# Kernel optimization log

Hardware: AMD Instinct MI355X
Metric: run time of the kernel (lower is better)

Reference implementation:

```python
import math
import jax, jax.numpy as jnp
from jax import lax

D_MODEL = 1024
BATCH = 8
SEQ = 4096
DEPTH = 2

HEAD_DIM = 64
ROPE_THETA = 500000.0
ROPE_FRAC = 4
QBLK = 128
EPS = 1e-6

DIFF_HEADS = 4
DIFF_DC = HEAD_DIM // 2
DIFF_DV = HEAD_DIM
MLSTM_HEADS = 4
MLSTM_DQK = HEAD_DIM
MLSTM_DV = HEAD_DIM
MLSTM_CHUNK = 64
CONV_W = 4
SB_HEADS = 4
SB_D = HEAD_DIM
DSA_HEADS = 4
DSA_D = HEAD_DIM
IDX_HEADS = 8
IDX_D = 32
DSA_TOPK_MAX = 256
N_BRANCH = 4
BRANCH_W = 4 * HEAD_DIM
D_FF = 2816

IN_COLS = (
    ("diff_q", DIFF_HEADS * 2 * DIFF_DC),
    ("diff_k", DIFF_HEADS * 2 * DIFF_DC),
    ("diff_v", DIFF_HEADS * DIFF_DV),
    ("ml_qk", 2 * MLSTM_HEADS * MLSTM_DQK),
    ("ml_v", MLSTM_HEADS * MLSTM_DV),
    ("ml_i", MLSTM_HEADS),
    ("ml_f", MLSTM_HEADS),
    ("ml_o", MLSTM_HEADS * MLSTM_DV),
    ("sb_q", SB_HEADS * SB_D),
    ("sb_k", SB_HEADS * SB_D),
    ("sb_v", SB_HEADS * SB_D),
    ("dsa_q", DSA_HEADS * DSA_D),
    ("dsa_k", DSA_D),
    ("dsa_v", DSA_D),
    ("idx_q", IDX_HEADS * IDX_D),
    ("idx_k", IDX_D),
    ("idx_w", IDX_HEADS),
    ("gates", N_BRANCH * D_MODEL),
)
N_IN = sum(w for _, w in IN_COLS)


def rmsnorm(x, g):
    xf = x.astype(jnp.float32)
    y = xf * lax.rsqrt(jnp.mean(xf * xf, axis=-1, keepdims=True) + EPS)
    return (y * g.astype(jnp.float32)).astype(x.dtype)


def rope(x, pos, rot_dim):
    half = rot_dim // 2
    inv = ROPE_THETA ** (-jnp.arange(half, dtype=jnp.float32) / half)
    ang = pos.astype(jnp.float32)[..., None] * inv
    ang = ang.reshape(ang.shape[:2] + (1,) * (x.ndim - 3) + (half,))
    cos, sin = jnp.cos(ang).astype(x.dtype), jnp.sin(ang).astype(x.dtype)
    x1, x2, rest = x[..., :half], x[..., half:rot_dim], x[..., rot_dim:]
    return jnp.concatenate([x1 * cos - x2 * sin, x1 * sin + x2 * cos, rest], axis=-1)


def split_cols(z):
    out, off = {}, 0
    for name, w in IN_COLS:
        out[name] = z[..., off:off + w]
        off += w
    return out


def causal_mask(q0, q1, strict):
    qpos = jnp.arange(q0, q1)[:, None]
    kpos = jnp.arange(q1)[None, :]
    return (kpos < qpos) if strict else (kpos <= qpos)


def sweep(block_fn, seq):
    return jnp.concatenate([block_fn(q0, q0 + QBLK) for q0 in range(0, seq, QBLK)], axis=1)


def swiglu(h, w_gu, w_down):
    g, u = jnp.split(h @ w_gu, 2, axis=-1)
    return (jax.nn.silu(g) * u) @ w_down


def causal_conv(x, w, b):
    y = lax.conv_general_dilated(x, w[:, None, :].astype(x.dtype), window_strides=(1,),
                                 padding=[(CONV_W - 1, 0)],
                                 dimension_numbers=("NWC", "WIO", "NWC"),
                                 feature_group_count=x.shape[-1])
    return y + b


def diff_attention(c, pos, qk_g, lam_p, head_g, layer_idx):
    B, S, _ = c["diff_q"].shape
    q = c["diff_q"].reshape(B, S, DIFF_HEADS, 2, DIFF_DC)
    k = c["diff_k"].reshape(B, S, DIFF_HEADS, 2, DIFF_DC)
    v = c["diff_v"].reshape(B, S, DIFF_HEADS, DIFF_DV)
    q = rope(rmsnorm(q, qk_g[0]), pos, DIFF_DC // ROPE_FRAC)
    k = rope(rmsnorm(k, qk_g[1]), pos, DIFF_DC // ROPE_FRAC)
    lam_init = 0.8 - 0.6 * math.exp(-0.3 * layer_idx)
    lp = lam_p.astype(jnp.float32)
    lam = jnp.exp(jnp.sum(lp[0] * lp[1])) - jnp.exp(jnp.sum(lp[2] * lp[3])) + lam_init
    scale = DIFF_DC ** -0.5

    def block(q0, q1):
        s = jnp.einsum("bqhcd,bkhcd->bhcqk", q[:, q0:q1], k[:, :q1]).astype(jnp.float32) * scale
        p = jax.nn.softmax(jnp.where(causal_mask(q0, q1, False), s, -jnp.inf), axis=-1)
        a = p[:, :, 0] - lam * p[:, :, 1]
        return jnp.einsum("bhqk,bkhd->bqhd", a.astype(v.dtype), v[:, :q1])

    o = rmsnorm(sweep(block, S), head_g) * (1.0 - lam_init)
    return o.reshape(B, S, DIFF_HEADS * DIFF_DV)


def mlstm_chunkwise(q, k, v, ig, lf):
    B, S, H, DK = q.shape
    DV = v.shape[-1]
    L = MLSTM_CHUNK
    NC = S // L

    def chunks(a):
        a = a.reshape((B, NC, L, H) + a.shape[3:])
        return jnp.moveaxis(a, (1, 3), (0, 2))

    tri = jnp.tril(jnp.ones((L, L), dtype=bool))

    def step(carry, inp):
        C, n, m = carry
        qb, kb, vb, ib, fb = inp
        b = jnp.cumsum(fb, axis=-1)
        dl = jnp.where(tri, b[..., :, None] - b[..., None, :] + ib[..., None, :], -jnp.inf)
        inter = b + m[..., None]
        mt = jnp.maximum(inter, jnp.max(dl, axis=-1))
        dw = jnp.exp(dl - mt[..., None])
        iw = jnp.exp(inter - mt)
        s = jnp.einsum("bhtd,bhsd->bhts", qb, kb) * dw
        num = iw[..., None] * jnp.einsum("bhtd,bhde->bhte", qb, C) + jnp.einsum("bhts,bhse->bhte", s, vb)
        den = iw * jnp.einsum("bhtd,bhd->bht", qb, n) + jnp.sum(s, axis=-1)
        h = num / jnp.maximum(jnp.abs(den), jnp.exp(-mt))[..., None]
        bl = b[..., -1]
        g = bl[..., None] - b + ib
        m_new = jnp.maximum(bl + m, jnp.max(g, axis=-1))
        decay = jnp.exp(bl + m - m_new)
        wk = jnp.exp(g - m_new[..., None])
        C = decay[..., None, None] * C + jnp.einsum("bhs,bhsd,bhse->bhde", wk, kb, vb)
        n = decay[..., None] * n + jnp.einsum("bhs,bhsd->bhd", wk, kb)
        return (C, n, m_new), h

    f32 = jnp.float32
    init = (jnp.zeros((B, H, DK, DV), f32), jnp.zeros((B, H, DK), f32), jnp.zeros((B, H), f32))
    _, hs = lax.scan(step, init, (chunks(q.astype(f32)), chunks(k.astype(f32)), chunks(v.astype(f32)),
                                  chunks(ig), chunks(lf)))
    return jnp.moveaxis(hs, (0, 2), (1, 3)).reshape(B, S, H, DV)


def mlstm(c, conv_w, conv_b, gate_b, head_g):
    B, S, _ = c["ml_v"].shape
    qk = jax.nn.silu(causal_conv(c["ml_qk"], conv_w, conv_b))
    q, k = jnp.split(qk, 2, axis=-1)
    q = q.reshape(B, S, MLSTM_HEADS, MLSTM_DQK) * (MLSTM_DQK ** -0.5)
    k = k.reshape(B, S, MLSTM_HEADS, MLSTM_DQK)
    v = c["ml_v"].reshape(B, S, MLSTM_HEADS, MLSTM_DV)
    gb = gate_b.astype(jnp.float32)
    ig = c["ml_i"].astype(jnp.float32) + gb[0]
    lf = jax.nn.log_sigmoid(c["ml_f"].astype(jnp.float32) + gb[1])
    h = mlstm_chunkwise(q, k, v, ig, lf).astype(c["ml_v"].dtype)
    o = jax.nn.sigmoid(c["ml_o"]).reshape(B, S, MLSTM_HEADS, MLSTM_DV)
    return (o * rmsnorm(h, head_g)).reshape(B, S, MLSTM_HEADS * MLSTM_DV)


def stick_breaking(c):
    B, S, _ = c["sb_q"].shape
    q = c["sb_q"].reshape(B, S, SB_HEADS, SB_D)
    k = c["sb_k"].reshape(B, S, SB_HEADS, SB_D)
    v = c["sb_v"].reshape(B, S, SB_HEADS, SB_D)
    scale = SB_D ** -0.5

    def block(q0, q1):
        z = jnp.einsum("bqhd,bkhd->bhqk", q[:, q0:q1], k[:, :q1]).astype(jnp.float32) * scale
        mask = causal_mask(q0, q1, True)
        log_1m = jnp.where(mask, jax.nn.log_sigmoid(-z), 0.0)
        after = lax.cumsum(log_1m, axis=3, reverse=True) - log_1m
        a = jnp.where(mask, jnp.exp(jax.nn.log_sigmoid(z) + after), 0.0)
        return jnp.einsum("bhqk,bkhd->bqhd", a.astype(v.dtype), v[:, :q1])

    return sweep(block, S).reshape(B, S, SB_HEADS * SB_D)


def dsa(c, pos, qk_g):
    B, S, _ = c["dsa_q"].shape
    q = rope(rmsnorm(c["dsa_q"].reshape(B, S, DSA_HEADS, DSA_D), qk_g[0]), pos, DSA_D // ROPE_FRAC)
    k = rope(rmsnorm(c["dsa_k"], qk_g[1]), pos, DSA_D // ROPE_FRAC)
    v = c["dsa_v"]
    qi = rope(c["idx_q"].reshape(B, S, IDX_HEADS, IDX_D), pos, IDX_D // ROPE_FRAC)
    ki = rope(c["idx_k"], pos, IDX_D // ROPE_FRAC)
    wi = c["idx_w"]
    topk = min(DSA_TOPK_MAX, S // 4)
    scale = DSA_D ** -0.5
    gather = jax.vmap(lambda a, i: a[i])

    def block(q0, q1):
        qpos = jnp.arange(q0, q1)
        r = jax.nn.relu(jnp.einsum("bqhd,bkd->bqhk", qi[:, q0:q1], ki[:, :q1]).astype(jnp.float32))
        score = jnp.einsum("bqh,bqhk->bqk", wi[:, q0:q1].astype(jnp.float32), r)
        score = jnp.where(jnp.arange(q1)[None, None, :] <= qpos[None, :, None], score, -jnp.inf)
        _, sel = lax.top_k(score, min(topk, q1))
        valid = sel <= qpos[None, :, None]
        ks, vs = gather(k, sel), gather(v, sel)
        s = jnp.einsum("bqhd,bqnd->bhqn", q[:, q0:q1], ks).astype(jnp.float32) * scale
        p = jax.nn.softmax(jnp.where(valid[:, None], s, -jnp.inf), axis=-1)
        return jnp.einsum("bhqn,bqnd->bqhd", p.astype(v.dtype), vs)

    return sweep(block, S).reshape(B, S, DSA_HEADS * DSA_D)


def setup_inputs(seed: int = 0) -> dict:
    key = jax.random.key(seed)
    ks = jax.random.split(key, 24)
    nrm = lambda k, shape, s: jax.random.normal(k, shape, jnp.float32) * s
    gain = lambda k, shape: 1.0 + 0.01 * jax.random.normal(k, shape, jnp.float32)
    ml_w = 2 * MLSTM_HEADS * MLSTM_DQK
    i_bias = nrm(ks[10], (DEPTH, MLSTM_HEADS), 0.1)
    f_bias = jnp.linspace(3.0, 6.0, MLSTM_HEADS)[None, :] + nrm(ks[11], (DEPTH, MLSTM_HEADS), 0.1)
    positions = (jnp.arange(SEQ, dtype=jnp.int32)[None, :]
                 + jax.random.randint(ks[1], (BATCH, 1), 0, 1024, dtype=jnp.int32))
    return {
        "x": nrm(ks[0], (BATCH, SEQ, D_MODEL), 1.0),
        "positions": positions,
        "ffn1_norm": gain(ks[2], (DEPTH, D_MODEL)),
        "ffn1_w_gu": nrm(ks[3], (DEPTH, D_MODEL, 2 * D_FF), D_MODEL ** -0.5),
        "ffn1_w_down": nrm(ks[4], (DEPTH, D_FF, D_MODEL), D_FF ** -0.5),
        "mix_norm": gain(ks[5], (DEPTH, D_MODEL)),
        "w_in": nrm(ks[6], (DEPTH, D_MODEL, N_IN), D_MODEL ** -0.5),
        "diff_qk_norm": gain(ks[7], (DEPTH, 2, DIFF_DC)),
        "diff_lambda": nrm(ks[8], (DEPTH, 4, DIFF_DC), 0.1),
        "diff_head_norm": gain(ks[9], (DEPTH, DIFF_DV)),
        "ml_conv_w": nrm(ks[12], (DEPTH, CONV_W, ml_w), CONV_W ** -0.5),
        "ml_conv_b": nrm(ks[13], (DEPTH, ml_w), 0.01),
        "ml_gate_bias": jnp.stack([i_bias, f_bias], axis=1),
        "ml_head_norm": gain(ks[14], (DEPTH, MLSTM_DV)),
        "dsa_qk_norm": gain(ks[15], (DEPTH, 2, DSA_D)),
        "w_branch": nrm(ks[16], (DEPTH, N_BRANCH, BRANCH_W, D_MODEL), BRANCH_W ** -0.5),
        "w_out": nrm(ks[17], (DEPTH, D_MODEL, D_MODEL), D_MODEL ** -0.5),
        "ffn2_norm": gain(ks[18], (DEPTH, D_MODEL)),
        "ffn2_w_gu": nrm(ks[19], (DEPTH, D_MODEL, 2 * D_FF), D_MODEL ** -0.5),
        "ffn2_w_down": nrm(ks[20], (DEPTH, D_FF, D_MODEL), D_FF ** -0.5),
    }


def reference(x, positions, ffn1_norm, ffn1_w_gu, ffn1_w_down, mix_norm, w_in, diff_qk_norm,
              diff_lambda, diff_head_norm, ml_conv_w, ml_conv_b, ml_gate_bias, ml_head_norm,
              dsa_qk_norm, w_branch, w_out, ffn2_norm, ffn2_w_gu, ffn2_w_down):
    B, S, _ = x.shape
    for l in range(DEPTH):
        x = x + 0.5 * swiglu(rmsnorm(x, ffn1_norm[l]), ffn1_w_gu[l], ffn1_w_down[l])
        h = rmsnorm(x, mix_norm[l])
        c = split_cols(h @ w_in[l])
# ... rest of the reference not shown
```

## Files before the change

### kernel.hip

```cpp
#include <hip/hip_runtime.h>
#include <hip/hip_cooperative_groups.h>
#include <cstdio>
#include <cstdint>
namespace cg = cooperative_groups;
#ifndef PROBE_DUP
#define PROBE_DUP 0
#endif
namespace pg8 {
#define PG8_LAS __attribute__((address_space(3)))
typedef unsigned short bf16_t;
typedef short bf16x8 __attribute__((ext_vector_type(8)));
typedef float f32x4 __attribute__((ext_vector_type(4)));
typedef unsigned u32x4 __attribute__((ext_vector_type(4)));
constexpr int BM = 256, BK = 64, HALF = 128, HTB = HALF * BK * 2  , STAGE_BYTES = 8 * HTB, NXCD = 8, WGM = 8;

__host__ __device__ __forceinline__ int lds_byte(int r, int c) { const int st = (r >> 4) * 2 + (c >> 5), rr = r & 15, cc = c & 31, ob = rr * 64 + cc * 2; return st * 1024 + (ob ^ (((ob >> 9) & 1) << 5)); }
__host__ __device__ __forceinline__ void stage_rc(int b, int& R, int& C) { const int st = b / 1024, sb = b % 1024, swz = sb ^ (((sb >> 9) & 1) << 5); R = (st >> 1) * 16 + swz / 64; C = (st & 1) * 32 + (swz % 64) / 2; }
__host__ __device__ __forceinline__ int perm32(int rho) { const int n = rho >> 4, i = rho & 15; return 8 * (i >> 2) + 4 * n + (i & 3); }

struct Unit { int pm, pn; };
struct Gemm { const bf16_t* A; const bf16_t* Bt; int M, N, K; };

struct StaticOrder {
    int nM, nN, nwg, G, c;
// ... 637 lines not shown
    ss += __shfl_xor(ss, 2);
    const float rr = (1.f - lam_init) / sqrtf(ss * (1.f / 64.f) + EPS);
    if (c == 0) {
        const float* hg = p.diff_head_norm + l * 64 + dvh * 32; u32x4* dst = (u32x4*)(O0 + tok * 256 + h * 64 + dvh * 32);
#pragma unroll
        for (int i = 0; i < 4; ++i) { u32x4 w; w.x = pk2(o[8 * i] * rr * hg[8 * i], o[8 * i + 1] * rr * hg[8 * i + 1]); w.y = pk2(o[8 * i + 2] * rr * hg[8 * i + 2], o[8 * i + 3] * rr * hg[8 * i + 3]);
            w.z = pk2(o[8 * i + 4] * rr * hg[8 * i + 4], o[8 * i + 5] * rr * hg[8 * i + 5]); w.w = pk2(o[8 * i + 6] * rr * hg[8 * i + 6], o[8 * i + 7] * rr * hg[8 * i + 7]); dst[i] = w; }
    }
    __syncthreads();
}

__device__ __forceinline__ unsigned pkbf(float lo, float hi) { unsigned r; asm("v_cvt_pk_bf16_f32 %0, %1, %2" : "=v"(r) : "v"(lo), "v"(hi)); return r; }
__device__ __forceinline__ void diffm_item(const Params& p, int l, int bh, int qb, LAS unsigned char* lds, int wv) {
    const int tid = tid_fresh(wv), lane = tid & 63, half = lane >> 5, r32 = lane & 31, b = bh >> 2, h = bh & 3;
    const bf16* Z = (const bf16*)(p.ws + WS_BIG); bf16* O0 = (bf16*)(p.ws + WS_O);
    LAS bf16* Ks = (LAS bf16*)lds; LAS bf16* Vt = Ks + 64 * 72;
    const float* lp = p.diff_lambda + l * 128; float s01 = 0.f, s23 = 0.f, gqm = 0.f, gkm = 0.f;
#pragma unroll 2
    for (int i = 0; i < 32; ++i) { s01 = fmaf(lp[i], lp[32 + i], s01); s23 = fmaf(lp[64 + i], lp[96 + i], s23);
        gqm = fmaxf(gqm, fabsf(p.diff_qk_norm[l * 64 + i])); gkm = fmaxf(gkm, fabsf(p.diff_qk_norm[l * 64 + 32 + i])); }
    const float lam_init = 0.8f - 0.6f * __expf(-0.3f * (float)l); const float lam = __expf(s01) - __expf(s23) + lam_init;
    const float coff = 5.65685424949238f * gqm * gkm;
    const int qw = qb * 256 + 32 * wv;
    const size_t tokb = (size_t)b * SEQ;
    s16x8 qf[2][2];
    { const bf16* qp = Z + (tokb + qw + r32) * ZP + h * 64 + half * 8;
#pragma unroll
      for (int c = 0; c < 2; ++c)
#pragma unroll
          for (int s = 0; s < 2; ++s) qf[c][s] = *(const s16x8*)(qp + c * 32 + 16 * s); }
    f32x16 oacc[2][2];
#pragma unroll
    for (int c = 0; c < 2; ++c)
#pragma unroll
        for (int db = 0; db < 2; ++db)
#pragma unroll
            for (int r = 0; r < 16; ++r) oacc[c][db][r] = 0.f;
    float ls0 = 0.f, ls1 = 0.f;
    const int nt = (qb + 1) * 4;
    const int kkey = tid >> 3, kch = tid & 7, vkey = tid & 63, vdc = tid >> 6;
    const bf16* kgp = Z + (tokb + kkey) * ZP + 256 + h * 64 + kch * 8;
    const bf16* vgp = Z + (tokb + vkey) * ZP + 512 + h * 64 + vdc * 8;
    u32x4 kreg = *(const u32x4*)kgp, vreg = *(const u32x4*)vgp;
#pragma unroll 1
    for (int t = 0; t < nt; ++t) {
        __syncthreads();
        *(LAS u32x4*)(Ks + kkey * 72 + kch * 8) = kreg;
        { LAS bf16* vd = Vt + (vdc * 8) * 72 + vkey;
          vd[0] = (bf16)(vreg.x & 0xffffu); vd[72] = (bf16)(vreg.x >> 16); vd[144] = (bf16)(vreg.y & 0xffffu); vd[216] = (bf16)(vreg.y >> 16);
          vd[288] = (bf16)(vreg.z & 0xffffu); vd[360] = (bf16)(vreg.z >> 16); vd[432] = (bf16)(vreg.w & 0xffffu); vd[504] = (bf16)(vreg.w >> 16); }
        __syncthreads();
        if (t + 1 < nt) { kreg = *(const u32x4*)(kgp + (size_t)(t + 1) * 64 * ZP); vreg = *(const u32x4*)(vgp + (size_t)(t + 1) * 64 * ZP); }
        const int k0 = t * 64;
#pragma unroll 1
        for (int sub = 0; sub < 2; ++sub) {
            const int kb = k0 + 32 * sub;
            if (kb <= qw + 31) {
                f32x16 s0, s1;
#pragma unroll
                for (int r = 0; r < 16; ++r) { s0[r] = 0.f; s1[r] = 0.f; }
                const LAS bf16* kr = Ks + (32 * sub + r32) * 72 + 8 * half;
#pragma unroll
                for (int s = 0; s < 2; ++s) {
                    const s16x8 a0 = *(const LAS s16x8*)(kr + 16 * s), a1 = *(const LAS s16x8*)(kr + 32 + 16 * s);
                    s0 = __builtin_amdgcn_mfma_f32_32x32x16_bf16(a0, qf[0][s], s0, 0, 0, 0);
                    s1 = __builtin_amdgcn_mfma_f32_32x32x16_bf16(a1, qf[1][s], s1, 0, 0, 0);
                }
                const bool diag = (kb + 31 > qw);
#pragma unroll
                for (int r = 0; r < 16; ++r) {
                    float p0 = __expf(s0[r] - coff), p1 = __expf(s1[r] - coff);
                    if (diag) { const int key = kb + 8 * (r >> 2) + 4 * half + (r & 3); if (key > qw + r32) { p0 = 0.f; p1 = 0.f; } }
                    ls0 += p0; ls1 += p1; s0[r] = p0; s1[r] = p1;
                }
#pragma unroll
                for (int s = 0; s < 2; ++s) {
                    u32x4 w0, w1;
                    w0.x = pkbf(s0[8 * s], s0[8 * s + 1]); w0.y = pkbf(s0[8 * s + 2], s0[8 * s + 3]); w0.z = pkbf(s0[8 * s + 4], s0[8 * s + 5]); w0.w = pkbf(s0[8 * s + 6], s0[8 * s + 7]);
                    w1.x = pkbf(s1[8 * s], s1[8 * s + 1]); w1.y = pkbf(s1[8 * s + 2], s1[8 * s + 3]); w1.z = pkbf(s1[8 * s + 4], s1[8 * s + 5]); w1.w = pkbf(s1[8 * s + 6], s1[8 * s + 7]);
                    const s16x8 pf0 = __builtin_bit_cast(s16x8, w0), pf1 = __builtin_bit_cast(s16x8, w1);
#pragma unroll
                    for (int db = 0; db < 2; ++db) {
                        const LAS bf16* vr = Vt + (db * 32 + r32) * 72 + 32 * sub + 16 * s + 4 * half;
                        const u32x2 v0 = *(const LAS u32x2*)vr, v1 = *(const LAS u32x2*)(vr + 8);
                        const u32x4 vv = (u32x4){v0.x, v0.y, v1.x, v1.y};
                        const s16x8 vf = __builtin_bit_cast(s16x8, vv);
                        oacc[0][db] = __builtin_amdgcn_mfma_f32_32x32x16_bf16(vf, pf0, oacc[0][db], 0, 0, 0);
                        oacc[1][db] = __builtin_amdgcn_mfma_f32_32x32x16_bf16(vf, pf1, oacc[1][db], 0, 0, 0);
                    }
                }
            }
        }
    }
    ls0 += __shfl_xor(ls0, 32); ls1 += __shfl_xor(ls1, 32);
    const float i0 = 1.f / ls0, i1 = lam / ls1;
    float ss = 0.f;
#pragma unroll
    for (int db = 0; db < 2; ++db)
#pragma unroll
        for (int r = 0; r < 16; ++r) { const float v = oacc[0][db][r] * i0 - oacc[1][db][r] * i1; oacc[0][db][r] = v; ss = fmaf(v, v, ss); }
    ss += __shfl_xor(ss, 32);
    const float rr = (1.f - lam_init) / sqrtf(ss * (1.f / 64.f) + EPS);
    const float* hg = p.diff_head_norm + l * 64;
    bf16* orow = O0 + (tokb + qw + r32) * 256 + h * 64;
#pragma unroll
    for (int db = 0; db < 2; ++db)
#pragma unroll
// ... 240 lines not shown
        if (sb <= th) {
            f32x16 sacc;
#pragma unroll
            for (int r = 0; r < 16; ++r) sacc[r] = 0.f;
#pragma unroll
            for (int s4 = 0; s4 < 4; ++s4) { const s16x8 ak = *(const LAS s16x8*)(Ks + (cl * 64 + sb * 32 + r32) * 72 + 16 * s4 + 8 * half);
                sacc = __builtin_amdgcn_mfma_f32_32x32x16_bf16(ak, qf[s4], sacc, 0, 0, 0); }
            const float* ap = MLS + MLN + bh * 4096 + c * 64 + sb * 32 + 4 * half;
#pragma unroll
            for (int g = 0; g < 4; ++g) { const f32x4 av = *(const f32x4*)(ap + 8 * g);
#pragma unroll
                for (int i = 0; i < 4; ++i) { const int s = sb * 32 + 8 * g + 4 * half + i; const float v = (s <= tloc) ? sacc[4 * g + i] * __expf(bs_t + av[i] - mt_t) : 0.f; sacc[4 * g + i] = v; rs += v; } }
#pragma unroll
            for (int s2 = 0; s2 < 2; ++s2) {
                u32x4 w; w.x = pkbf(sacc[8 * s2], sacc[8 * s2 + 1]); w.y = pkbf(sacc[8 * s2 + 2], sacc[8 * s2 + 3]); w.z = pkbf(sacc[8 * s2 + 4], sacc[8 * s2 + 5]); w.w = pkbf(sacc[8 * s2 + 6], sacc[8 * s2 + 7]);
                const s16x8 pf = __builtin_bit_cast(s16x8, w);
#pragma unroll
                for (int eb = 0; eb < 2; ++eb) {
                    const LAS bf16* vr = VT + (cl * 64 + eb * 32 + r32) * 72 + sb * 32 + 16 * s2 + 4 * half;
                    const u32x2 v0 = *(const LAS u32x2*)vr, v1 = *(const LAS u32x2*)(vr + 8);
                    const u32x4 vv = (u32x4){v0.x, v0.y, v1.x, v1.y};
                    oacc[eb] = __builtin_amdgcn_mfma_f32_32x32x16_bf16(__builtin_bit_cast(s16x8, vv), pf, oacc[eb], 0, 0, 0);
                }
            }
        }
    }
    rs += __shfl_xor(rs, 32);
    const float den = iw_t * qn + rs;
    const float dn = 1.f / fmaxf(fabsf(den), __expf(-mt_t));
    float ss = 0.f;
#pragma unroll
    for (int eb = 0; eb < 2; ++eb)
#pragma unroll
        for (int r = 0; r < 16; ++r) { const float v = oacc[eb][r] * dn; oacc[eb][r] = v; ss = fmaf(v, v, ss); }
    ss += __shfl_xor(ss, 32);
    const float rr = 1.f / sqrtf(ss * (1.f / 64.f) + EPS);
    const size_t tok = (size_t)b * SEQ + tseq;
    const float* hg = p.ml_head_norm + l * 64;
#pragma unroll
    for (int eb = 0; eb < 2; ++eb)
#pragma unroll
        for (int g = 0; g < 4; ++g) { const int e0 = eb * 32 + 8 * g + 4 * half; const f32x4 gg = *(const f32x4*)(hg + e0);
            const u32x2 og = *(const u32x2*)(Z + tok * ZP + 1536 + h * 64 + e0);
            u32x2 w; w.x = pkbf(sigmoidf_(bflo(og.x)) * oacc[eb][4 * g] * rr * gg[0], sigmoidf_(bfhi(og.x)) * oacc[eb][4 * g + 1] * rr * gg[1]);
            w.y = pkbf(sigmoidf_(bflo(og.y)) * oacc[eb][4 * g + 2] * rr * gg[2], sigmoidf_(bfhi(og.y)) * oacc[eb][4 * g + 3] * rr * gg[3]);
            *(u32x2*)(O1 + tok * 256 + h * 64 + e0) = w; }
}
__device__ __forceinline__ float relu_(float x) { return __builtin_amdgcn_fmed3f(x, 0.f, __builtin_inff()); }
__device__ __forceinline__ unsigned key16(float s) { const float f = __builtin_amdgcn_fmed3f(floorf(fmaf(s, 512.f, 32768.f)), 0.f, 65535.f); return (unsigned)f; }
__device__ __forceinline__ unsigned mono_bits(float s) { s = (s == 0.f) ? 0.f : s; const unsigned u = __float_as_uint(s); return (u & 0x80000000u) ? ~u : (u | 0x80000000u); }
__device__ __forceinline__ void dsa_item(const Params& p, int lds_l, int b, int qt, LAS unsigned char* lds, int wv) {
    const int tid = tid_fresh(wv), lane = tid & 63, w = wv, half = lane >> 5, r32 = lane & 31;
    const bf16* Z = (const bf16*)(p.ws + WS_BIG); const float* ZS = (const float*)(p.ws + WS_ZS); const bf16* IK = (const bf16*)(p.ws + WS_IK); bf16* O3 = (bf16*)(p.ws + WS_O + 3 * OB_STRIDE);
    LAS unsigned* hist = (LAS unsigned*)lds + w * 1024;
    LAS unsigned* maskw = (LAS unsigned*)(lds + 32768);
    LAS bf16* KC = (LAS bf16*)(lds + 49152);
    LAS bf16* Kd = (LAS bf16*)(lds + 81920); LAS bf16* VTd = Kd + 64 * 72;
    const size_t tokb = (size_t)b * SEQ; const int tb = qt * 32 + 4 * w;
    const int ntiles = qt + 1, nkeys = ntiles * 32, nchunks = (ntiles + 15) >> 4;
    s16x8 aq0, aq1;
    { const int qrow = 2 * ((r32 >> 2) & 1) + (r32 >> 4), hrow = 4 * ((r32 >> 3) & 1) + (r32 & 3);
      const bf16* ap = Z + (tokb + tb + qrow) * ZP + 2816 + hrow * 32 + half * 8; aq0 = *(const s16x8*)ap; aq1 = *(const s16x8*)(ap + 16); }
    float wq[2][8];
#pragma unroll
    for (int s = 0; s < 2; ++s) { const float* wp = ZS + (tokb + tb + 2 * half + s) * ZSP + 160; const f32x4 x0 = *(const f32x4*)wp, x1 = *(const f32x4*)(wp + 4);
        wq[s][0] = x0[0]; wq[s][1] = x0[1]; wq[s][2] = x0[2]; wq[s][3] = x0[3]; wq[s][4] = x1[0]; wq[s][5] = x1[1]; wq[s][6] = x1[2]; wq[s][7] = x1[3]; }
    unsigned tau[4], prefix[4]; int quota[4], krem[4], eqs[2]; bool allsel[4];
    LAS unsigned* cand = (LAS unsigned*)(lds + 100352) + w * 1024;
    LAS unsigned* oflag = (LAS unsigned*)(lds + LDS_BYTES - 48);
    const unsigned lowmask = (1u << r32) - 1u;
#define DSA_SCORES(ktl, sc) do { const LAS bf16* kp_ = KC + ((ktl) * 32 + r32) * 32 + half * 8; \
        const s16x8 b0_ = *(const LAS s16x8*)kp_, b1_ = *(const LAS s16x8*)(kp_ + 16); f32x16 a_ = {0.f, 0.f, 0.f, 0.f, 0.f, 0.f, 0.f, 0.f, 0.f, 0.f, 0.f, 0.f, 0.f, 0.f, 0.f, 0.f}; \
        a_ = __builtin_amdgcn_mfma_f32_32x32x16_bf16(aq0, b0_, a_, 0, 0, 0); a_ = __builtin_amdgcn_mfma_f32_32x32x16_bf16(aq1, b1_, a_, 0, 0, 0); \
        _Pragma("unroll") for (int s_ = 0; s_ < 2; ++s_) { float pt_ = wq[s_][0] * relu_(a_[8 * s_]); \
            _Pragma("unroll") for (int j_ = 1; j_ < 8; ++j_) pt_ = fmaf(wq[s_][j_], relu_(a_[8 * s_ + j_]), pt_); sc[s_] = pt_; } } while (0)
    int mode = (qt >= 8) ? 0 : 1;
#pragma unroll 1
    for (int attempt = 0; attempt < 2; ++attempt) {
        const int npass = (qt >= 8) ? (mode ? 4 : 2) : 0;
#pragma unroll
        for (int g = 0; g < 4; ++g) { tau[g] = 0u; prefix[g] = 0u; quota[g] = 1 << 30; krem[g] = 256; allsel[g] = true; }
        eqs[0] = 0; eqs[1] = 0;
        if (tid == 0) *oflag = 0u;
#pragma unroll 1
        for (int pass = 0; pass <= npass; ++pass) {
            const bool comp = (pass == npass);
            const int shift = 8 * (npass - 1 - pass);
            if (!comp) {
#pragma unroll
                for (int i = 0; i < 4; ++i) *(LAS u32x4*)(hist + (i * 64 + lane) * 4) = (u32x4){0u, 0u, 0u, 0u};
            }
            const unsigned pfa = half ? prefix[2] : prefix[0], pfb = half ? prefix[3] : prefix[1];
            const int ta = tb + 2 * half, tbq = ta + 1;
            u32x4 pre[4];
#pragma unroll
            for (int i = 0; i < 4; ++i) { const int kb = (tid * 16 + i * 8192) >> 6; pre[i] = (kb < nkeys) ? *(const u32x4*)((const unsigned char*)(IK + tokb * 32) + tid * 16 + i * 8192) : (u32x4){0u, 0u, 0u, 0u}; }
#pragma unroll 1
            for (int ch = 0; ch < nchunks; ++ch) {
                __syncthreads();
#pragma unroll
                for (int i = 0; i < 4; ++i) *(LAS u32x4*)((LAS unsigned char*)KC + tid * 16 + i * 8192) = pre[i];
                __syncthreads();
                if (ch + 1 < nchunks) {
#pragma unroll
                    for (int i = 0; i < 4; ++i) { const int kb = (ch + 1) * 512 + ((tid * 16 + i * 8192) >> 6);
                        pre[i] = (kb < nkeys) ? *(const u32x4*)((const unsigned char*)(IK + (tokb + (size_t)(ch + 1) * 512) * 32) + tid * 16 + i * 8192) : (u32x4){0u, 0u, 0u, 0u}; }
                }
                const int nt = min(16, ntiles - ch * 16);
                if (!comp) {
#pragma unroll 2
                    for (int ktl = 0; ktl < nt; ++ktl) {
                        float sc[2]; DSA_SCORES(ktl, sc);
                        const int key = (ch * 16 + ktl) * 32 + r32;
                        const float sa = sc[0], sb = sc[1];
                        const unsigned ma = mode ? mono_bits(sa) : key16(sa), mb = mode ? mono_bits(sb) : key16(sb);
                        const bool oka = (key <= ta) && (pass == 0 || (ma >> (shift + 8)) == pfa);
                        const bool okb = (key <= tbq) && (pass == 0 || (mb >> (shift + 8)) == pfb);
                        if (oka) __hip_atomic_fetch_add(hist + (2 * half) * 256 + ((ma >> shift) & 255u), 1u, __ATOMIC_RELAXED, __HIP_MEMORY_SCOPE_WORKGROUP);
                        if (okb) __hip_atomic_fetch_add(hist + (2 * half + 1) * 256 + ((mb >> shift) & 255u), 1u, __ATOMIC_RELAXED, __HIP_MEMORY_SCOPE_WORKGROUP);
                    }
                } else {
#pragma unroll 1
                    for (int ktl = 0; ktl < nt; ++ktl) {
                        float sc[2]; DSA_SCORES(ktl, sc);
                        const int key = (ch * 16 + ktl) * 32 + r32;
#pragma unroll
                        for (int s = 0; s < 2; ++s) {
                            const unsigned taus = half ? tau[2 + s] : tau[s]; const int quo = half ? quota[2 + s] : quota[s]; const bool alls = half ? allsel[2 + s] : allsel[s];
                            const unsigned mex = mono_bits(sc[s]); const unsigned m = mode ? mex : key16(sc[s]); const bool valid = key <= tb + 2 * half + s;
                            const bool eq = valid && (m == taus);
                            const unsigned beq = (unsigned)(__ballot(eq) >> (32 * half));
                            const int rank = eqs[s] + __popc(beq & lowmask);
                            const bool takeeq = mode ? (rank < quo) : alls;
                            const bool sel = valid && ((m > taus) || (eq && takeeq));
                            const unsigned bsel = (unsigned)(__ballot(sel) >> (32 * half));
                            if (r32 == 0) maskw[(4 * w + 2 * half + s) * 128 + ch * 16 + ktl] = bsel;
                            if (mode == 0 && !alls && eq && rank < 128) { cand[((2 * half + s) * 128 + rank) * 2] = mex; cand[((2 * half + s) * 128 + rank) * 2 + 1] = (unsigned)key; }
                            eqs[s] += __popc(beq);
                        }
                    }
                }
            }
            if (!comp) {
                LDS_WAIT();
#pragma unroll
                for (int g = 0; g < 4; ++g) {
                    const u32x4 cv = *(const LAS u32x4*)(hist + g * 256 + lane * 4);
                    const int c0 = (int)cv.x, c1 = (int)cv.y, c2 = (int)cv.z, c3 = (int)cv.w, tot = c0 + c1 + c2 + c3;
                    int v = tot;
#pragma unroll
                    for (int d = 1; d < 64; d <<= 1) { const int n = __shfl_down(v, d); if (lane + d < 64) v += n; }
                    const int a3 = v - tot, a2 = a3 + c3, a1 = a2 + c2, a0 = a1 + c1; const int k = krem[g];
                    int fb = -1, fa = 0, fc = 0;
                    if (a3 < k && a3 + c3 >= k) { fb = 3; fa = a3; fc = c3; }
                    else if (a2 < k && a2 + c2 >= k) { fb = 2; fa = a2; fc = c2; }
                    else if (a1 < k && a1 + c1 >= k) { fb = 1; fa = a1; fc = c1; }
                    else if (a0 < k && a0 + c0 >= k) { fb = 0; fa = a0; fc = c0; }
                    const unsigned long long mk = __ballot(fb >= 0);
                    const int src = (int)__builtin_ctzll(mk | (1ull << 63));
                    const int bin = __shfl(4 * lane + fb, src), above = __shfl(fa, src), cnt = __shfl(fc, src);
                    prefix[g] = (prefix[g] << 8) | (unsigned)bin; krem[g] = k - above;
                    if (pass == npass - 1) { tau[g] = prefix[g]; quota[g] = krem[g]; allsel[g] = (cnt == krem[g]); }
                }
            }
        }
        if (mode == 0 && npass) {
            LDS_WAIT();
#pragma unroll
            for (int g = 0; g < 4; ++g) {
                if (!allsel[g]) {
                    const int n = __shfl(eqs[g & 1], 32 * (g >> 1)), need = quota[g];
                    if (n > 128) { if (lane == 0) *oflag = 1u; }
                    else {
#pragma unroll 1
                        for (int i0 = 0; i0 < n; i0 += 64) {
                            const int i = i0 + lane; const bool act = i < n;
                            const unsigned mi = act ? cand[(g * 128 + i) * 2] : 0u, ki = act ? cand[(g * 128 + i) * 2 + 1] : 0u; int rank = 0;
#pragma unroll 1
                            for (int j = 0; j < n; ++j) { const unsigned mj = cand[(g * 128 + j) * 2], kj = cand[(g * 128 + j) * 2 + 1]; rank += ((mj > mi) || (mj == mi && kj < ki)) ? 1 : 0; }
                            if (act && rank < need) __hip_atomic_fetch_or(maskw + (4 * w + g) * 128 + (ki >> 5), 1u << (ki & 31u), __ATOMIC_RELAXED, __HIP_MEMORY_SCOPE_WORKGROUP);
                        }
                    }
                }
            }
        }
        __syncthreads();
        const unsigned of = *oflag;
        __syncthreads();
        if (mode == 0 && of != 0u) { mode = 1; continue; }
        break;
    }
    __syncthreads();
    {
        const float* sgn = p.dsa_qk_norm + lds_l * 128; float gqm = 0.f, gkm = 0.f;
#pragma unroll 2
        for (int i = 0; i < 64; ++i) { gqm = fmaxf(gqm, fabsf(sgn[i])); gkm = fmaxf(gkm, fabsf(sgn[64 + i])); }
        const float coff = 8.f * gqm * gkm;
        const int cb = w & 3, ksp = w >> 2, ql = 8 * cb + (r32 >> 2), hh = r32 & 3;
        s16x8 qf[4];
        { const bf16* qp = Z + (tokb + qt * 32 + ql) * ZP + 2560 + hh * 64 + 8 * half;
#pragma unroll
          for (int s4 = 0; s4 < 4; ++s4) qf[s4] = *(const s16x8*)(qp + 16 * s4); }
        f32x16 oacc[2];
#pragma unroll
        for (int db = 0; db < 2; ++db)
#pragma unroll
            for (int r = 0; r < 16; ++r) oacc[db][r] = 0.f;
        float lsum = 0.f;
        const int nT = (ntiles + 1) >> 1;
        const int skey = tid >> 3, sseg = tid & 7;
        const float* sgp = ZS + (tokb + skey) * ZSP + sseg * 16;
        f32x4 pr[4];
#pragma unroll
        for (int i = 0; i < 4; ++i) pr[i] = *(const f32x4*)(sgp + 4 * i);
#pragma unroll 1
        for (int tT = 0; tT < nT; ++tT) {
            __syncthreads();
            if (sseg < 4) {
                u32x4 w0, w1; w0.x = pkbf(pr[0][0], pr[0][1]); w0.y = pkbf(pr[0][2], pr[0][3]); w0.z = pkbf(pr[1][0], pr[1][1]); w0.w = pkbf(pr[1][2], pr[1][3]);
                w1.x = pkbf(pr[2][0], pr[2][1]); w1.y = pkbf(pr[2][2], pr[2][3]); w1.z = pkbf(pr[3][0], pr[3][1]); w1.w = pkbf(pr[3][2], pr[3][3]);
                *(LAS u32x4*)(Kd + skey * 72 + sseg * 16) = w0; *(LAS u32x4*)(Kd + skey * 72 + sseg * 16 + 8) = w1;
            } else {
                LAS bf16* vd = VTd + ((sseg - 4) * 16) * 72 + skey;
#pragma unroll
                for (int i = 0; i < 4; ++i) { const unsigned a0 = pkbf(pr[i][0], pr[i][1]), a1 = pkbf(pr[i][2], pr[i][3]);
                    vd[(4 * i) * 72] = (bf16)(a0 & 0xffffu); vd[(4 * i + 1) * 72] = (bf16)(a0 >> 16); vd[(4 * i + 2) * 72] = (bf16)(a1 & 0xffffu); vd[(4 * i + 3) * 72] = (bf16)(a1 >> 16); }
            }
            __syncthreads();
            if (tT + 1 < nT) {
#pragma unroll
                for (int i = 0; i < 4; ++i) pr[i] = *(const f32x4*)(sgp + (size_t)(tT + 1) * 64 * ZSP + 4 * i);
            }
            const int st = 2 * tT + ksp;
            if (st < ntiles) {
                const unsigned mw = maskw[ql * 128 + st];
                f32x16 sacc;
#pragma unroll
                for (int r = 0; r < 16; ++r) sacc[r] = 0.f;
#pragma unroll
                for (int s4 = 0; s4 < 4; ++s4) { const s16x8 ak = *(const LAS s16x8*)(Kd + (32 * ksp + r32) * 72 + 16 * s4 + 8 * half);
                    sacc = __builtin_amdgcn_mfma_f32_32x32x16_bf16(ak, qf[s4], sacc, 0, 0, 0); }
#pragma unroll
                for (int r = 0; r < 16; ++r) { const int kbit = 8 * (r >> 2) + 4 * half + (r & 3); const float pe = ((mw >> kbit) & 1u) ? __expf(sacc[r] - coff) : 0.f; sacc[r] = pe; lsum += pe; }
#pragma unroll
                for (int s2 = 0; s2 < 2; ++s2) {
                    u32x4 wp; wp.x = pkbf(sacc[8 * s2], sacc[8 * s2 + 1]); wp.y = pkbf(sacc[8 * s2 + 2], sacc[8 * s2 + 3]); wp.z = pkbf(sacc[8 * s2 + 4], sacc[8 * s2 + 5]); wp.w = pkbf(sacc[8 * s2 + 6], sacc[8 * s2 + 7]);
                    const s16x8 pf = __builtin_bit_cast(s16x8, wp);
#pragma unroll
                    for (int db = 0; db < 2; ++db) {
                        const LAS bf16* vr = VTd + (db * 32 + r32) * 72 + 32 * ksp + 16 * s2 + 4 * half;
                        const u32x2 v0 = *(const LAS u32x2*)vr, v1 = *(const LAS u32x2*)(vr + 8);
                        const u32x4 vv = (u32x4){v0.x, v0.y, v1.x, v1.y};
                        oacc[db] = __builtin_amdgcn_mfma_f32_32x32x16_bf16(__builtin_bit_cast(s16x8, vv), pf, oacc[db], 0, 0, 0);
                    }
                }
            }
        }
        lsum += __shfl_xor(lsum, 32);
        __syncthreads();
        LAS float* xch = (LAS float*)(lds + 49152) + (w & 3) * (33 * 64);
        if (ksp == 1) {
#pragma unroll
            for (int db = 0; db < 2; ++db)
#pragma unroll
                for (int r = 0; r < 16; ++r) xch[(db * 16 + r) * 64 + lane] = oacc[db][r];
            xch[32 * 64 + lane] = lsum;
        }
        __syncthreads();
        if (ksp == 0) {
            const float is = 1.f / (lsum + xch[32 * 64 + lane]);
            bf16* orow = O3 + (tokb + qt * 32 + ql) * 256 + hh * 64;
#pragma unroll
            for (int db = 0; db < 2; ++db)
#pragma unroll
                for (int g = 0; g < 4; ++g) { const int d0 = db * 32 + 8 * g + 4 * half;
                    const float x0 = (oacc[db][4 * g] + xch[(db * 16 + 4 * g) * 64 + lane]) * is, x1 = (oacc[db][4 * g + 1] + xch[(db * 16 + 4 * g + 1) * 64 + lane]) * is;
                    const float x2 = (oacc[db][4 * g + 2] + xch[(db * 16 + 4 * g + 2) * 64 + lane]) * is, x3 = (oacc[db][4 * g + 3] + xch[(db * 16 + 4 * g + 3) * 64 + lane]) * is;
                    u32x2 wo; wo.x = pkbf(x0, x1); wo.y = pkbf(x2, x3); *(u32x2*)(orow + d0) = wo; }
        }
    }
#undef DSA_SCORES
    __syncthreads();
}

constexpr int Q_ML = 32, Q_DIFF = 512, Q_DSA = 1024, Q_SB = 256, Q_TOTAL = Q_ML + Q_DIFF + Q_DSA + Q_SB;
__device__ __forceinline__ int next_item(unsigned* ctr, LAS int* slot, int wv) {
    __syncthreads();
    if (tid_fresh(wv) == 0) *slot = (int)atomicAdd(ctr, 1u);
    __syncthreads();
    return *slot;
}
__device__ __forceinline__ void mixer_phase1(int l, LAS unsigned char* lds, int wv, int co = 0) {
    LAS int* slot = (LAS int*)(lds + LDS_BYTES - 64);
    { const Params p = load_params(); unsigned* ctr = (unsigned*)(p.ws + WS_CTL) + 64 * (4 * l + 0 + co);
      for (;;) { const int it = next_item(ctr, slot, wv); if (it >= Q_DIFF) break; diffm_item(p, l, it & 31, 15 - (it >> 5), lds, wv); } }
    { const Params p = load_params(); unsigned* ctr = (unsigned*)(p.ws + WS_CTL) + 64 * (4 * l + 1 + co);
      for (;;) { const int it = next_item(ctr, slot, wv); if (it >= 512) break; mlB_item(p, l, it & 31, it >> 5, lds, wv); } }
}
__device__ __forceinline__ void mixer_phase2(int l, LAS unsigned char* lds, int wv, int co = 0) {
    LAS int* slot = (LAS int*)(lds + LDS_BYTES - 64);
    { const Params p = load_params(); unsigned* ctr = (unsigned*)(p.ws + WS_CTL) + 64 * (4 * l + 2 + co);
      for (;;) { const int it = next_item(ctr, slot, wv); if (it >= 32 + Q_DSA) break;
          if (it < 32) mlS_item(p, it, wv); else { const int i = it - 32; dsa_item(p, l, i & 7, 127 - (i >> 3), lds, wv); } } }
}
__device__ __forceinline__ void mixer_phase3(int l, LAS unsigned char* lds, int wv, int co = 0) {
    LAS int* slot = (LAS int*)(lds + LDS_BYTES - 64);
    { const Params p = load_params(); unsigned* ctr = (unsigned*)(p.ws + WS_CTL) + 64 * (4 * l + 3 + co);
      for (;;) { const int it = next_item(ctr, slot, wv); if (it >= 512) break; mlD_item(p, l, it & 31, it >> 5, lds, wv); } }
    { const Params p = load_params(); unsigned* ctr = (unsigned*)(p.ws + WS_CTL) + 64 * (8 + l + co);
      for (;;) { const int it = next_item(ctr, slot, wv); if (it >= Q_SB) break; sb_item(p, it >> 3, it & 7, lds, wv); } }
}

#define XB_TMO      128
// ... 20 lines not shown
    for (;;) {
        sum = 0u; cnt = 0u; mine = 0u;
#pragma unroll
        for (unsigned j = 0; j < 16; ++j) { const unsigned c = xb_ld(&bar[XB_XCNT(j)]); sum += c; cnt += (c > 0u) ? 1u : 0u; mine = (j == x) ? c : mine; }
        if (sum == G) break;
        __builtin_amdgcn_s_sleep(1);
        if ((++sp & 255u) == 0u) { if (xb_ld(&bar[XB_TMO])) break; if (sp > XB_SPIN_CAP) { atomicAdd(&bar[XB_TMO], 1u); break; } }
    }
    nloc = mine > 0u ? mine : 1u; nx = cnt > 0u ? cnt : 1u;
}
__device__ __forceinline__ void gsync(LAS unsigned char* lds, int wv) {
    asm volatile("s_waitcnt vmcnt(0)" ::: "memory");
    __syncthreads();
    if (tid_fresh(wv) == 0) {
        const Params p = load_params(); unsigned* bar = (unsigned*)(p.ws + WS_CTL) + CW_BAR;
        volatile LAS unsigned* st = (volatile LAS unsigned*)(lds + LDS_BYTES - 32);
        const unsigned x = xb_xcc_id();
        __builtin_amdgcn_s_waitcnt(0);
        unsigned nloc = st[0], nx = st[1];
        if (nloc == 0u) { xcd_barrier_complete(bar, x, nloc, nx); st[0] = nloc; st[1] = nx; }
        const unsigned old = xb_add(&bar[XB_XSUB(x)], 1u);
        const unsigned gen = old / nloc;
        if (old + 1u == (gen + 1u) * nloc) {
            __builtin_amdgcn_fence(__ATOMIC_RELEASE, "agent");
            asm volatile("s_waitcnt vmcnt(0)" ::: "memory");
            const unsigned og = xb_add(&bar[XB_TOP], 1u);
            const unsigned tg = og / nx;
            if (og + 1u == (tg + 1u) * nx) xb_add(&bar[XB_TOPGEN], 1u);
            else XB_SPIN(xb_ld(&bar[XB_TOPGEN]) == tg, bar);
            __builtin_amdgcn_fence(__ATOMIC_ACQUIRE, "agent");
            xb_add(&bar[XB_XGEN(x)], 1u);
            asm volatile("s_waitcnt vmcnt(0)" ::: "memory");
        } else {
            XB_SPIN(xb_ld(&bar[XB_XGEN(x)]) == gen, bar);
            __builtin_amdgcn_fence(__ATOMIC_ACQUIRE, "agent");
            asm volatile("s_waitcnt vmcnt(0)" ::: "memory");
        }
    }
    __syncthreads();
}

#define PH_LOCALS const Params p = load_params(); const int tid = tid_fresh(wv), lane = tid & 63, wave = tid >> 6; const int gw = (int)blockIdx.x * NWAVES + wave, ngw = (int)gridDim.x * NWAVES; \
    (void)lane; (void)gw; (void)ngw; bf16* HN = (bf16*)(p.ws + WS_HN); bf16* BIGB = (bf16*)(p.ws + WS_BIG); (void)HN; (void)BIGB;
template <int l> __device__ __forceinline__ void layer_body(cg::grid_group& grid, LAS unsigned char* lds, const int wv) {
        { PH_LOCALS const unsigned char* wl = p.ws + WS_W + (size_t)l * WL_STRIDE; EpiSwiglu E{l * 3 + 0}; run_gemm(lds, HN, (const bf16*)(wl + WL_GU1), T, 2 * FF, D, E, wv); }
        gsync(lds, wv);
        { PH_LOCALS const unsigned char* wl = p.ws + WS_W + (size_t)l * WL_STRIDE; EpiResid E{l == 0 ? 1 : 0, 0.5f, l * 3 + 1}; run_gemm(lds, BIGB, (const bf16*)(wl + WL_D1), T, D, FF, E, wv); }
        gsync(lds, wv);
        { PH_LOCALS const unsigned char* wl = p.ws + WS_W + (size_t)l * WL_STRIDE; EpiZ E{l * 3 + 1}; run_gemm(lds, HN, (const bf16*)(wl + WL_INA), T, 3328, D, E, wv); }
        gsync(lds, wv);
        { PH_LOCALS if (gw < 32) ml_prepass(p, l, gw, lane); prep_phase(p, l, gw, ngw, lane); }
        gsync(lds, wv);
        mixer_phase1(l, lds, wv);
        gsync(lds, wv);
        mixer_phase2(l, lds, wv);
        gsync(lds, wv);
        mixer_phase3(l, lds, wv);
        gsync(lds, wv);
#pragma unroll 1
        for (int hb = 0; hb < 2; ++hb) {
            { PH_LOCALS const unsigned char* wl = p.ws + WS_W + (size_t)l * WL_STRIDE; EpiSig E{l * 3 + 1}; run_gemm(lds, HN, (const bf16*)(wl + WL_G) + (size_t)hb * 2 * D * D, T, 2 * D, D, E, wv); }
            gsync(lds, wv);
#pragma unroll 1
            for (int bb = 0; bb < 2; ++bb) {
                PH_LOCALS const unsigned char* wl = p.ws + WS_W + (size_t)l * WL_STRIDE; const int b = hb * 2 + bb;
                EpiGate E{bb * D, b == 0 ? 1 : 0};
                run_gemm(lds, (const bf16*)(p.ws + WS_O + b * OB_STRIDE), (const bf16*)(wl + WL_BR) + (size_t)b * D * 256, T, D, 256, E, wv);
            }
            gsync(lds, wv);
        }
        { PH_LOCALS const unsigned char* wl = p.ws + WS_W + (size_t)l * WL_STRIDE; EpiResid E{0, 1.0f, l * 3 + 2}; run_gemm(lds, (const bf16*)(p.ws + WS_BIG + 128 * MiB), (const bf16*)(wl + WL_OUT), T, D, D, E, wv); }
        gsync(lds, wv);
        { PH_LOCALS const unsigned char* wl = p.ws + WS_W + (size_t)l * WL_STRIDE; EpiSwiglu E{l * 3 + 2}; run_gemm(lds, HN, (const bf16*)(wl + WL_GU2), T, 2 * FF, D, E, wv); }
        gsync(lds, wv);
        { PH_LOCALS const unsigned char* wl = p.ws + WS_W + (size_t)l * WL_STRIDE; EpiResid E{0, 0.5f, (l + 1 < DEPTH) ? (l + 1) * 3 : -1}; run_gemm(lds, BIGB, (const bf16*)(wl + WL_D2), T, D, FF, E, wv); }
        if (l + 1 < DEPTH) gsync(lds, wv);
    }

__global__ void __launch_bounds__(NTHR, 2) hybrid_fwd(Params p_unused) {
    extern __shared__ __attribute__((aligned(16))) unsigned char lds_raw[];
    LAS unsigned char* lds = (LAS unsigned char*)lds_raw;
    cg::grid_group grid = cg::this_grid();
    const int wv = __builtin_amdgcn_readfirstlane((int)threadIdx.x >> 6);
    {
        PH_LOCALS
        SegRun R; R.base = 0; R.gw = gw; R.ngw = ngw; R.lane = lane; R.scr = (LAS float*)(lds + wave * 8704);
        for (int l = 0; l < DEPTH; ++l) convert_weights(p, l, R);
        if (blockIdx.x == 0 && tid < 64) ((unsigned*)(p.ws + WS_CTL))[64 * tid] = 0u;
        if (blockIdx.x == 0) for (int i = tid; i < XCD_BAR_WORDS; i += NTHR) ((unsigned*)(p.ws + WS_CTL))[CW_BAR + i] = 0u;
        if (tid < 8) ((LAS unsigned*)(lds + LDS_BYTES - 32))[tid] = 0u;
        for (int i = gw * 64 + lane; i < 5 * T; i += ngw * 64) { const int a_ = 1 + i / T; rs_ptr(p, a_)[i % T] = 0ull; }
        xb_rows(p.x, HN, rs_ptr(p, 0), gw, ngw, lane);
    }
    grid.sync();
    xcd_post(wv);
    layer_body<0>(grid, lds, wv);
    layer_body<1>(grid, lds, wv);
}

extern "C" void kernel_launch(void* const* d_in, const int* in_sizes, int n_in, void* d_out, int out_size, void* d_ws, size_t ws_size, hipStream_t stream) {
    static int grid = 0;
    if (grid == 0) {
        if (n_in != 20 || out_size != T * D || ws_size < WS_END2) { fprintf(stderr, "kernel_launch: unexpected shapes (n_in %d out %d ws %zu)\n", n_in, out_size, ws_size); grid = -1; return; }
        int dev = 0, cus = 0, per_cu = 0;
        hipGetDevice(&dev); hipDeviceGetAttribute(&cus, hipDeviceAttributeMultiprocessorCount, dev);
        hipFuncSetAttribute((const void*)hybrid_fwd, hipFuncAttributeMaxDynamicSharedMemorySize, LDS_BYTES);
        hipOccupancyMaxActiveBlocksPerMultiprocessor(&per_cu, (const void*)hybrid_fwd, NTHR, LDS_BYTES);
        if (per_cu < 1) { fprintf(stderr, "kernel_launch: occupancy query says %d\n", per_cu); per_cu = 1; }
        (void)hipGetLastError();
        grid = cus * 1;
// ... 14 lines not shown
```

Baseline: 7.104 ms.

## Use single-pass 1024-bin packed histogram for DSA top-k threshold selection

Replaces the two-pass 8-bit radix histogram used for DSA top-k selection (mode 0) with a single pass over a 1024-bin histogram. Each bin holds two 16-bit counts packed into one 32-bit word, and a wave-wide prefix scan finds the threshold bin. To make room, the LDS regions are rearranged and the tie-candidate buffer is shrunk from 128 to 96 entries, which makes the overflow fallback trigger more often. It also fully unrolls the key sub-loop in an attention kernel and adds PROBE_DUP debug hooks that are disabled by default.

```diff
diff --git a/kernel.hip b/kernel.hip
--- a/kernel.hip
+++ b/kernel.hip
@@ -713,7 +713,7 @@
         __syncthreads();
         if (t + 1 < nt) { kreg = *(const u32x4*)(kgp + (size_t)(t + 1) * 64 * ZP); vreg = *(const u32x4*)(vgp + (size_t)(t + 1) * 64 * ZP); }
         const int k0 = t * 64;
-#pragma unroll 1
+#pragma unroll
         for (int sub = 0; sub < 2; ++sub) {
             const int kb = k0 + 32 * sub;
             if (kb <= qw + 31) {
@@ -1060,10 +1060,10 @@
 __device__ __forceinline__ void dsa_item(const Params& p, int lds_l, int b, int qt, LAS unsigned char* lds, int wv) {
     const int tid = tid_fresh(wv), lane = tid & 63, w = wv, half = lane >> 5, r32 = lane & 31;
     const bf16* Z = (const bf16*)(p.ws + WS_BIG); const float* ZS = (const float*)(p.ws + WS_ZS); const bf16* IK = (const bf16*)(p.ws + WS_IK); bf16* O3 = (bf16*)(p.ws + WS_O + 3 * OB_STRIDE);
-    LAS unsigned* hist = (LAS unsigned*)lds + w * 1024;
-    LAS unsigned* maskw = (LAS unsigned*)(lds + 32768);
-    LAS bf16* KC = (LAS bf16*)(lds + 49152);
-    LAS bf16* Kd = (LAS bf16*)(lds + 81920); LAS bf16* VTd = Kd + 64 * 72;
+    LAS unsigned* hist = (LAS unsigned*)lds + w * 2048;
+    LAS unsigned* maskw = (LAS unsigned*)(lds + 65536);
+    LAS bf16* KC = (LAS bf16*)(lds + 81920);
+    LAS bf16* Kd = (LAS bf16*)lds; LAS bf16* VTd = Kd + 64 * 72;
     const size_t tokb = (size_t)b * SEQ; const int tb = qt * 32 + 4 * w;
     const int ntiles = qt + 1, nkeys = ntiles * 32, nchunks = (ntiles + 15) >> 4;
     s16x8 aq0, aq1;
@@ -1074,7 +1074,7 @@
     for (int s = 0; s < 2; ++s) { const float* wp = ZS + (tokb + tb + 2 * half + s) * ZSP + 160; const f32x4 x0 = *(const f32x4*)wp, x1 = *(const f32x4*)(wp + 4);
         wq[s][0] = x0[0]; wq[s][1] = x0[1]; wq[s][2] = x0[2]; wq[s][3] = x0[3]; wq[s][4] = x1[0]; wq[s][5] = x1[1]; wq[s][6] = x1[2]; wq[s][7] = x1[3]; }
     unsigned tau[4], prefix[4]; int quota[4], krem[4], eqs[2]; bool allsel[4];
-    LAS unsigned* cand = (LAS unsigned*)(lds + 100352) + w * 1024;
+    LAS unsigned* cand = (LAS unsigned*)(lds + 114688) + w * 768;
     LAS unsigned* oflag = (LAS unsigned*)(lds + LDS_BYTES - 48);
     const unsigned lowmask = (1u << r32) - 1u;
 #define DSA_SCORES(ktl, sc) do { const LAS bf16* kp_ = KC + ((ktl) * 32 + r32) * 32 + half * 8; \
@@ -1085,7 +1085,7 @@
     int mode = (qt >= 8) ? 0 : 1;
 #pragma unroll 1
     for (int attempt = 0; attempt < 2; ++attempt) {
-        const int npass = (qt >= 8) ? (mode ? 4 : 2) : 0;
+        const int npass = (qt >= 8) ? (mode ? 4 : 1) : 0;
 #pragma unroll
         for (int g = 0; g < 4; ++g) { tau[g] = 0u; prefix[g] = 0u; quota[g] = 1 << 30; krem[g] = 256; allsel[g] = true; }
         eqs[0] = 0; eqs[1] = 0;
@@ -1096,7 +1096,7 @@
             const int shift = 8 * (npass - 1 - pass);
             if (!comp) {
 #pragma unroll
-                for (int i = 0; i < 4; ++i) *(LAS u32x4*)(hist + (i * 64 + lane) * 4) = (u32x4){0u, 0u, 0u, 0u};
+                for (int i = 0; i < 8; ++i) *(LAS u32x4*)(hist + (i * 64 + lane) * 4) = (u32x4){0u, 0u, 0u, 0u};
             }
             const unsigned pfa = half ? prefix[2] : prefix[0], pfb = half ? prefix[3] : prefix[1];
             const int ta = tb + 2 * half, tbq = ta + 1;
@@ -1116,16 +1116,22 @@
                 }
                 const int nt = min(16, ntiles - ch * 16);
                 if (!comp) {
-#pragma unroll 2
+#pragma unroll 4
                     for (int ktl = 0; ktl < nt; ++ktl) {
                         float sc[2]; DSA_SCORES(ktl, sc);
                         const int key = (ch * 16 + ktl) * 32 + r32;
                         const float sa = sc[0], sb = sc[1];
-                        const unsigned ma = mode ? mono_bits(sa) : key16(sa), mb = mode ? mono_bits(sb) : key16(sb);
+                        if (mode == 0) {
+                            const unsigned ba = key16(sa) >> 6, bb = key16(sb) >> 6;
+                            if (key <= ta) __hip_atomic_fetch_add(hist + (2 * half) * 512 + (ba >> 1), (ba & 1u) ? 0x10000u : 1u, __ATOMIC_RELAXED, __HIP_MEMORY_SCOPE_WORKGROUP);
+                            if (key <= tbq) __hip_atomic_fetch_add(hist + (2 * half + 1) * 512 + (bb >> 1), (bb & 1u) ? 0x10000u : 1u, __ATOMIC_RELAXED, __HIP_MEMORY_SCOPE_WORKGROUP);
+                        } else {
+                        const unsigned ma = mono_bits(sa), mb = mono_bits(sb);
                         const bool oka = (key <= ta) && (pass == 0 || (ma >> (shift + 8)) == pfa);
                         const bool okb = (key <= tbq) && (pass == 0 || (mb >> (shift + 8)) == pfb);
                         if (oka) __hip_atomic_fetch_add(hist + (2 * half) * 256 + ((ma >> shift) & 255u), 1u, __ATOMIC_RELAXED, __HIP_MEMORY_SCOPE_WORKGROUP);
                         if (okb) __hip_atomic_fetch_add(hist + (2 * half + 1) * 256 + ((mb >> shift) & 255u), 1u, __ATOMIC_RELAXED, __HIP_MEMORY_SCOPE_WORKGROUP);
+                        }
                     }
                 } else {
 #pragma unroll 1
@@ -1135,7 +1141,7 @@
 #pragma unroll
                         for (int s = 0; s < 2; ++s) {
                             const unsigned taus = half ? tau[2 + s] : tau[s]; const int quo = half ? quota[2 + s] : quota[s]; const bool alls = half ? allsel[2 + s] : allsel[s];
-                            const unsigned mex = mono_bits(sc[s]); const unsigned m = mode ? mex : key16(sc[s]); const bool valid = key <= tb + 2 * half + s;
+                            const unsigned m = mode ? mono_bits(sc[s]) : (key16(sc[s]) >> 6); const bool valid = key <= tb + 2 * half + s;
                             const bool eq = valid && (m == taus);
                             const unsigned beq = (unsigned)(__ballot(eq) >> (32 * half));
                             const int rank = eqs[s] + __popc(beq & lowmask);
@@ -1143,7 +1149,7 @@
                             const bool sel = valid && ((m > taus) || (eq && takeeq));
                             const unsigned bsel = (unsigned)(__ballot(sel) >> (32 * half));
                             if (r32 == 0) maskw[(4 * w + 2 * half + s) * 128 + ch * 16 + ktl] = bsel;
-                            if (mode == 0 && !alls && eq && rank < 128) { cand[((2 * half + s) * 128 + rank) * 2] = mex; cand[((2 * half + s) * 128 + rank) * 2 + 1] = (unsigned)key; }
+                            if (mode == 0 && !alls && eq && rank < 96) { cand[((2 * half + s) * 96 + rank) * 2] = mono_bits(sc[s]); cand[((2 * half + s) * 96 + rank) * 2 + 1] = (unsigned)key; }
                             eqs[s] += __popc(beq);
                         }
                     }
@@ -1151,6 +1157,27 @@
             }
             if (!comp) {
                 LDS_WAIT();
+                if (mode == 0) {
+#pragma unroll
+                    for (int g = 0; g < 4; ++g) {
+                        const u32x4 w0 = *(const LAS u32x4*)(hist + g * 512 + lane * 8), w1 = *(const LAS u32x4*)(hist + g * 512 + lane * 8 + 4);
+                        const unsigned wd[8] = {w0.x, w0.y, w0.z, w0.w, w1.x, w1.y, w1.z, w1.w};
+                        int c[16], tot = 0;
+#pragma unroll
+                        for (int j = 0; j < 8; ++j) { c[2 * j] = (int)(wd[j] & 0xffffu); c[2 * j + 1] = (int)(wd[j] >> 16); tot += c[2 * j] + c[2 * j + 1]; }
+                        int v = tot;
+#pragma unroll
+                        for (int d = 1; d < 64; d <<= 1) { const int n = __shfl_down(v, d); if (lane + d < 64) v += n; }
+                        const int k = krem[g]; int a = v - tot, fb = -1, fa = 0, fc = 0;
+#pragma unroll
+                        for (int j = 15; j >= 0; --j) { if (fb < 0 && a < k && a + c[j] >= k) { fb = j; fa = a; fc = c[j]; } a += c[j]; }
+                        const unsigned long long mk = __ballot(fb >= 0);
+                        const int src = (int)__builtin_ctzll(mk | (1ull << 63));
+                        const int bin = __shfl(16 * lane + fb, src), above = __shfl(fa, src), cnt = __shfl(fc, src);
+                        prefix[g] = (unsigned)bin; krem[g] = k - above;
+                        tau[g] = prefix[g]; quota[g] = krem[g]; allsel[g] = (cnt == krem[g]);
+                    }
+                } else {
 #pragma unroll
                 for (int g = 0; g < 4; ++g) {
                     const u32x4 cv = *(const LAS u32x4*)(hist + g * 256 + lane * 4);
@@ -1170,6 +1197,7 @@
                     prefix[g] = (prefix[g] << 8) | (unsigned)bin; krem[g] = k - above;
                     if (pass == npass - 1) { tau[g] = prefix[g]; quota[g] = krem[g]; allsel[g] = (cnt == krem[g]); }
                 }
+                }
             }
         }
         if (mode == 0 && npass) {
@@ -1178,14 +1206,14 @@
             for (int g = 0; g < 4; ++g) {
                 if (!allsel[g]) {
                     const int n = __shfl(eqs[g & 1], 32 * (g >> 1)), need = quota[g];
-                    if (n > 128) { if (lane == 0) *oflag = 1u; }
+                    if (n > 96) { if (lane == 0) *oflag = 1u; }
                     else {
 #pragma unroll 1
                         for (int i0 = 0; i0 < n; i0 += 64) {
                             const int i = i0 + lane; const bool act = i < n;
-                            const unsigned mi = act ? cand[(g * 128 + i) * 2] : 0u, ki = act ? cand[(g * 128 + i) * 2 + 1] : 0u; int rank = 0;
+                            const unsigned mi = act ? cand[(g * 96 + i) * 2] : 0u, ki = act ? cand[(g * 96 + i) * 2 + 1] : 0u; int rank = 0;
 #pragma unroll 1
-                            for (int j = 0; j < n; ++j) { const unsigned mj = cand[(g * 128 + j) * 2], kj = cand[(g * 128 + j) * 2 + 1]; rank += ((mj > mi) || (mj == mi && kj < ki)) ? 1 : 0; }
+                            for (int j = 0; j < n; ++j) { const unsigned mj = cand[(g * 96 + j) * 2], kj = cand[(g * 96 + j) * 2 + 1]; rank += ((mj > mi) || (mj == mi && kj < ki)) ? 1 : 0; }
                             if (act && rank < need) __hip_atomic_fetch_or(maskw + (4 * w + g) * 128 + (ki >> 5), 1u << (ki & 31u), __ATOMIC_RELAXED, __HIP_MEMORY_SCOPE_WORKGROUP);
                         }
                     }
@@ -1266,7 +1294,7 @@
         }
         lsum += __shfl_xor(lsum, 32);
         __syncthreads();
-        LAS float* xch = (LAS float*)(lds + 49152) + (w & 3) * (33 * 64);
+        LAS float* xch = (LAS float*)(lds + 81920) + (w & 3) * (33 * 64);
         if (ksp == 1) {
 #pragma unroll
             for (int db = 0; db < 2; ++db)
@@ -1393,10 +1421,19 @@
         { PH_LOCALS if (gw < 32) ml_prepass(p, l, gw, lane); prep_phase(p, l, gw, ngw, lane); }
         gsync(lds, wv);
         mixer_phase1(l, lds, wv);
+#if PROBE_DUP & 1
+        gsync(lds, wv); mixer_phase1(l, lds, wv, 16);
+#endif
         gsync(lds, wv);
         mixer_phase2(l, lds, wv);
+#if PROBE_DUP & 2
+        gsync(lds, wv); mixer_phase2(l, lds, wv, 16);
+#endif
         gsync(lds, wv);
         mixer_phase3(l, lds, wv);
+#if PROBE_DUP & 4
+        gsync(lds, wv); mixer_phase3(l, lds, wv, 16);
+#endif
         gsync(lds, wv);
 #pragma unroll 1
         for (int hb = 0; hb < 2; ++hb) {
```

Measured after the change: 6.971 ms. About the same (-1.9%).
